# Performance work log

Hardware: AMD Instinct MI355X
Metric: run time of the kernel (lower is better)

## Reference

```python
"""One layer of a conditioned bidirectional hybrid encoder, applied to two request groups with shared weights.

Inputs: x_prompt (BATCH, SEQ, D_MODEL), x_sample (DEC_BATCH, DEC_SEQ, D_MODEL),
        c_prompt (BATCH, D_MODEL), c_sample (DEC_BATCH, D_MODEL), plus per-layer weights stacked on a leading DEPTH axis.
Outputs: (y_prompt (BATCH, SEQ, D_MODEL), y_sample (DEC_BATCH, DEC_SEQ, D_MODEL)).

Layer: adaLN(c) -> [RMSNorm, modulate] -> single combined input projection -> parallel branches
  A: dilated sliding-window attention (3 head groups, (window, dilation) = (128,1),(512,4),(2048,16), centred),
     group outputs merged per position by their softmax denominators, projected to D_MODEL
  B: short gated convolution y = W_out(B * conv3(C * h)), centred depthwise width-3 conv
  sigmoid-gated merge of the branches -> output projection -> gated residual
  then [RMSNorm, modulate] -> squared-ReLU MLP -> gated residual; final RMSNorm.
"""
import jax, jax.numpy as jnp
from jax import lax


D_MODEL = 1024
BATCH = 4
SEQ = 4096
DEPTH = 1
DEC_BATCH = 2
DEC_SEQ = 16384

HEAD_DIM = 64
HEADS_PER_GROUP = 8
DILATION_GROUPS = ((128, 1), (512, 4), (2048, 16))
N_GROUPS = 3
N_ATT_HEADS = N_GROUPS * HEADS_PER_GROUP
ATT_WIDTH = N_ATT_HEADS * HEAD_DIM
ATT_OUT_WIDTH = HEADS_PER_GROUP * HEAD_DIM
CONV_DIM = D_MODEL
CONV_WIDTH = 3
D_FF = 4 * D_MODEL
ROPE_THETA = 10000.0
EPS = 1e-6
NEG = -1e30
SPLIT_SIZES = (ATT_WIDTH, ATT_WIDTH, ATT_WIDTH, CONV_DIM, CONV_DIM, CONV_DIM, D_MODEL, D_MODEL)
IN_WIDTH = 3 * ATT_WIDTH + 3 * CONV_DIM + 2 * D_MODEL


def rms_norm(x, g):
    xf = x.astype(jnp.float32)
    y = xf * lax.rsqrt(jnp.mean(xf * xf, axis=-1, keepdims=True) + EPS)
    return (y * g.astype(jnp.float32)).astype(x.dtype)


def rope(x, pos):
    half = HEAD_DIM // 2
    inv = 1.0 / (ROPE_THETA ** (jnp.arange(half, dtype=jnp.float32) / half))
    ang = pos.astype(jnp.float32)[:, None] * inv[None, :]
    cos = jnp.cos(ang)[None, :, None, :]
    sin = jnp.sin(ang)[None, :, None, :]
    xf = x.astype(jnp.float32)
    x1, x2 = xf[..., :half], xf[..., half:]
    return jnp.concatenate([x1 * cos - x2 * sin, x2 * cos + x1 * sin], axis=-1).astype(x.dtype)


def banded_attention(q, k, v, half):
    n, L, H, hd = q.shape
    blk = half
    nb = -(-L // blk)
    pad = nb * blk - L
    qb = jnp.pad(q, ((0, 0), (0, pad), (0, 0), (0, 0))).reshape(n, nb, blk, H, hd)
    kp = jnp.pad(k, ((0, 0), (blk, pad + blk), (0, 0), (0, 0))).reshape(n, nb + 2, blk, H, hd)
    vp = jnp.pad(v, ((0, 0), (blk, pad + blk), (0, 0), (0, 0))).reshape(n, nb + 2, blk, H, hd)
    kb = jnp.concatenate([kp[:, :-2], kp[:, 1:-1], kp[:, 2:]], axis=2)
    vb = jnp.concatenate([vp[:, :-2], vp[:, 1:-1], vp[:, 2:]], axis=2)
    s = jnp.einsum("nbqhd,nbkhd->nbhqk", qb, kb, preferred_element_type=jnp.float32) * (hd ** -0.5)
    qpos = jnp.arange(nb)[:, None] * blk + jnp.arange(blk)[None, :]
    kpos = jnp.arange(nb)[:, None] * blk - blk + jnp.arange(3 * blk)[None, :]
    rel = kpos[:, None, :] - qpos[:, :, None]
    valid = (jnp.abs(rel) <= half) & (kpos[:, None, :] >= 0) & (kpos[:, None, :] < L)
    s = jnp.where(valid[None, :, None, :, :], s, NEG)
    m = jnp.max(s, axis=-1, keepdims=True)
    p = jnp.exp(s - m)
    den = jnp.sum(p, axis=-1)
    o = jnp.einsum("nbhqk,nbkhd->nbqhd", p.astype(v.dtype), vb, preferred_element_type=jnp.float32)
    den_t = jnp.transpose(den, (0, 1, 3, 2))
    o = o / den_t[..., None]
    lse = jnp.transpose(m[..., 0], (0, 1, 3, 2)) + jnp.log(den_t)
    o = o.reshape(n, nb * blk, H, hd)[:, :L]
    lse = lse.reshape(n, nb * blk, H)[:, :L]
    return o, lse


def dilated_group(q, k, v, window, dil):
    B, S, H, hd = q.shape
    L = S // dil
    half = window // (2 * dil)

    def to_res(t):
        return t.reshape(B, L, dil, H, hd).transpose(0, 2, 1, 3, 4).reshape(B * dil, L, H, hd)

    o, lse = banded_attention(to_res(q), to_res(k), to_res(v), half)
    o = o.reshape(B, dil, L, H, hd).transpose(0, 2, 1, 3, 4).reshape(B, S, H, hd)
    lse = lse.reshape(B, dil, L, H).transpose(0, 2, 1, 3).reshape(B, S, H)
    return o, lse


def token_mixer(xn, w_in, conv_w, conv_b, w_attn_out, w_conv_out, w_mix_out):
    B, S, _ = xn.shape
    proj = jnp.einsum("bsd,de->bse", xn, w_in)
    points = []
    acc = 0
    for sz in SPLIT_SIZES[:-1]:
        acc += sz
        points.append(acc)
    q, k, v, h, c_gate, b_gate, g_att, g_conv = jnp.split(proj, points, axis=-1)
    pos = jnp.arange(S)
    q = rope(q.reshape(B, S, N_ATT_HEADS, HEAD_DIM), pos)
    k = rope(k.reshape(B, S, N_ATT_HEADS, HEAD_DIM), pos)
    v = v.reshape(B, S, N_ATT_HEADS, HEAD_DIM)
    outs = []
    lses = []
    for gi, (window, dil) in enumerate(DILATION_GROUPS):
        lo, hi = gi * HEADS_PER_GROUP, (gi + 1) * HEADS_PER_GROUP
        o, lse = dilated_group(q[:, :, lo:hi], k[:, :, lo:hi], v[:, :, lo:hi], window, dil)
        outs.append(o)
        lses.append(lse)
    wts = jax.nn.softmax(jnp.stack(lses, axis=0), axis=0)
    att = jnp.sum(wts[..., None] * jnp.stack(outs, axis=0), axis=0)
    att = att.astype(xn.dtype).reshape(B, S, ATT_OUT_WIDTH)
    att = jnp.einsum("bse,ed->bsd", att, w_attn_out)
    u = c_gate * h
    r = CONV_WIDTH // 2
    up = jnp.pad(u, ((0, 0), (r, r), (0, 0)))
    conv = conv_b[None, None, :]
    for t in range(CONV_WIDTH):
        conv = conv + up[:, t:t + S] * conv_w[t][None, None, :]
    cv = jnp.einsum("bse,ed->bsd", b_gate * conv, w_conv_out)
    merged = jax.nn.sigmoid(g_att) * att + jax.nn.sigmoid(g_conv) * cv
    return jnp.einsum("bsd,de->bse", merged, w_mix_out)


def encoder(x, c, w_ada, b_ada, norm1_g, w_in, conv_w, conv_b, w_attn_out, w_conv_out,
            w_mix_out, norm2_g, w_mlp_in, w_mlp_out, final_norm_g):
    for l in range(DEPTH):
        mod = jnp.einsum("bd,de->be", jax.nn.silu(c), w_ada[l]) + b_ada[l]
        sh1, sc1, gt1, sh2, sc2, gt2 = jnp.split(mod, 6, axis=-1)
        xn = rms_norm(x, norm1_g[l]) * (1.0 + sc1[:, None, :]) + sh1[:, None, :]
        x = x + gt1[:, None, :] * token_mixer(xn, w_in[l], conv_w[l], conv_b[l], w_attn_out[l],
                                              w_conv_out[l], w_mix_out[l])
        xn = rms_norm(x, norm2_g[l]) * (1.0 + sc2[:, None, :]) + sh2[:, None, :]
        hdn = jnp.square(jax.nn.relu(jnp.einsum("bsd,df->bsf", xn, w_mlp_in[l])))
        x = x + gt2[:, None, :] * jnp.einsum("bsf,fd->bsd", hdn, w_mlp_out[l])
    return rms_norm(x, final_norm_g)


def setup_inputs(seed: int = 0) -> dict:
    key = jax.random.key(seed)
    ks = jax.random.split(key, 20)
    f32 = jnp.float32
    nrm = lambda k, shape, s: jax.random.normal(k, shape, f32) * s
    return {
        "x_prompt": nrm(ks[0], (BATCH, SEQ, D_MODEL), 1.0),
        "x_sample": nrm(ks[1], (DEC_BATCH, DEC_SEQ, D_MODEL), 1.0),
        "c_prompt": nrm(ks[2], (BATCH, D_MODEL), 1.0),
        "c_sample": nrm(ks[3], (DEC_BATCH, D_MODEL), 1.0),
        "w_ada": nrm(ks[4], (DEPTH, D_MODEL, 6 * D_MODEL), 0.5 * D_MODEL ** -0.5),
        "b_ada": nrm(ks[5], (DEPTH, 6 * D_MODEL), 0.02),
        "norm1_g": 1.0 + nrm(ks[6], (DEPTH, D_MODEL), 0.02),
        "w_in": nrm(ks[7], (DEPTH, D_MODEL, IN_WIDTH), D_MODEL ** -0.5),
        "conv_w": nrm(ks[8], (DEPTH, CONV_WIDTH, CONV_DIM), CONV_WIDTH ** -0.5),
        "conv_b": nrm(ks[9], (DEPTH, CONV_DIM), 0.02),
        "w_attn_out": nrm(ks[10], (DEPTH, ATT_OUT_WIDTH, D_MODEL), ATT_OUT_WIDTH ** -0.5),
        "w_conv_out": nrm(ks[11], (DEPTH, CONV_DIM, D_MODEL), CONV_DIM ** -0.5),
        "w_mix_out": nrm(ks[12], (DEPTH, D_MODEL, D_MODEL), D_MODEL ** -0.5),
        "norm2_g": 1.0 + nrm(ks[13], (DEPTH, D_MODEL), 0.02),
        "w_mlp_in": nrm(ks[14], (DEPTH, D_MODEL, D_FF), D_MODEL ** -0.5),
        "w_mlp_out": nrm(ks[15], (DEPTH, D_FF, D_MODEL), D_FF ** -0.5),
        "final_norm_g": 1.0 + nrm(ks[16], (D_MODEL,), 0.02),
    }


def reference(x_prompt, x_sample, c_prompt, c_sample, w_ada, b_ada, norm1_g, w_in, conv_w, conv_b,
              w_attn_out, w_conv_out, w_mix_out, norm2_g, w_mlp_in, w_mlp_out, final_norm_g):
    y_prompt = encoder(x_prompt, c_prompt, w_ada, b_ada, norm1_g, w_in, conv_w, conv_b, w_attn_out,
                       w_conv_out, w_mix_out, norm2_g, w_mlp_in, w_mlp_out, final_norm_g)
    y_sample = encoder(x_sample, c_sample, w_ada, b_ada, norm1_g, w_in, conv_w, conv_b, w_attn_out,
                       w_conv_out, w_mix_out, norm2_g, w_mlp_in, w_mlp_out, final_norm_g)
    return (y_prompt, y_sample)
```

## Files before the change

### kernel.hip

```cpp
#include <hip/hip_runtime.h>
#include <hip/hip_cooperative_groups.h>
#include <cstdio>
#include <cstdint>
namespace cg = cooperative_groups;
namespace pg8 {
#define PG8_LAS __attribute__((address_space(3)))
typedef unsigned short bf16_t;
typedef short bf16x8 __attribute__((ext_vector_type(8)));
typedef float f32x4 __attribute__((ext_vector_type(4)));
typedef unsigned u32x4 __attribute__((ext_vector_type(4)));
constexpr int BM = 256, BK = 64, HALF = 128, HTB = HALF * BK * 2  , STAGE_BYTES = 8 * HTB, NXCD = 8, WGM = 8;

__host__ __device__ __forceinline__ int lds_byte(int r, int c) { const int st = (r >> 4) * 2 + (c >> 5), rr = r & 15, cc = c & 31, ob = rr * 64 + cc * 2; return st * 1024 + (ob ^ (((ob >> 9) & 1) << 5)); }
__host__ __device__ __forceinline__ void stage_rc(int b, int& R, int& C) { const int st = b / 1024, sb = b % 1024, swz = sb ^ (((sb >> 9) & 1) << 5); R = (st >> 1) * 16 + swz / 64; C = (st & 1) * 32 + (swz % 64) / 2; }
__host__ __device__ __forceinline__ int perm32(int rho) { const int n = rho >> 4, i = rho & 15; return 8 * (i >> 2) + 4 * n + (i & 3); }

struct Unit { int pm, pn; };
struct Gemm { const bf16_t* A; const bf16_t* Bt; int M, N, K; };

struct StaticOrder {
    int nM, nN, nwg, G, c;
    __host__ __device__ void init(int M, int N, int G_, int c_) { nM = M / BM; nN = N / BM; nwg = nM * nN; G = G_; c = c_; }
    __host__ __device__ bool next(int i, Unit& u) const {
        const long L = (long)i * G + c; if (L >= nwg) return false;
// ... 118 lines not shown
#undef PG8_SA
#undef PG8_SB
#undef PG8_STAGE
#undef PG8_LDA
#undef PG8_LDB
#undef PG8_MMA
#undef PG8_WAIT_V
#undef PG8_WAIT_L
#undef PG8_BAR
#undef PG8_SCHED
}
}

#define GAS __attribute__((address_space(1)))
#define LAS __attribute__((address_space(3)))
typedef unsigned short bf16;
typedef unsigned v4u __attribute__((ext_vector_type(4)));
typedef unsigned v2u __attribute__((ext_vector_type(2)));
typedef float f32x4 __attribute__((ext_vector_type(4)));
constexpr int DM = 1024, MTOT = 49152, MC = 16384, NCHUNK = 3, NB = 6;
constexpr int NIN = 9728, DFF = 4096, QW = 1536, ATTO = 512;
constexpr float EPS = 1e-6f;
constexpr float QSCALE = 0.125f * 1.4426950408889634f;
constexpr int NWAVES = 8;
constexpr size_t MiB = 1u << 20;
constexpr size_t WS_MOD = 1 * MiB, WS_ROPE = 2 * MiB, WS_WIN = 6 * MiB, WS_WAO = 25 * MiB, WS_WCO = 26 * MiB, WS_WMO = 28 * MiB, WS_WMI = 30 * MiB, WS_WMO2 = 38 * MiB;
constexpr size_t WS_Q = 48 * MiB, WS_K = 96 * MiB, WS_V = 144 * MiB, WS_U = 192 * MiB, WS_BG = 224 * MiB, WS_GA = 256 * MiB, WS_GC = 288 * MiB;
constexpr size_t WS_ATT = 320 * MiB, WS_CVIN = 336 * MiB, WS_T1 = 368 * MiB, WS_MRG = 400 * MiB, WS_XN2 = 432 * MiB, WS_END = 464 * MiB;
constexpr size_t WS_LSE = 46 * MiB;
constexpr size_t WS_HDN = 48 * MiB;
constexpr int LDS_BYTES = 147456;

__device__ __forceinline__ unsigned pkbf(float lo, float hi) { unsigned r; asm volatile("v_cvt_pk_bf16_f32 %0, %1, %2" : "=v"(r) : "v"(lo), "v"(hi)); return r; }
__device__ __forceinline__ float bflo(unsigned u) { return __builtin_bit_cast(float, u << 16); }
__device__ __forceinline__ float bfhi(unsigned u) { return __builtin_bit_cast(float, u & 0xffff0000u); }
__device__ __forceinline__ float wave_sum(float v) {
#pragma unroll
    for (int o = 1; o < 64; o <<= 1) v += __shfl_xor(v, o);
    return v;
}
__device__ __forceinline__ float wave_max(float v) {
#pragma unroll
    for (int o = 1; o < 64; o <<= 1) v = fmaxf(v, __shfl_xor(v, o));
    return v;
}
__device__ __forceinline__ float sigmoidf_(float x) { return __builtin_amdgcn_rcpf(1.f + __expf(-x)); }
__device__ __forceinline__ void rowinfo(int chunk, int r, int& bi, int& s, int& S) { if (chunk == 0) { bi = r >> 12; s = r & 4095; S = 4096; } else { bi = 3 + chunk; s = r; S = 16384; } }

namespace pg8 {
struct EpiIn {
    static constexpr bool PERM = true, AFTER_DRAIN = false;
    int chunk; unsigned char* ws;
    __device__ __forceinline__ void operator()(const f32x4 (&acc)[2][2][4][2], const Unit& u, int wr, int wc, int fr, int fq) const {
        const int pn = u.pn; const int row0 = u.pm * BM + wr * 64 + fr;
        bf16_t* const Q = (bf16_t*)(ws + WS_Q); bf16_t* const K = (bf16_t*)(ws + WS_K); bf16_t* const V = (bf16_t*)(ws + WS_V); bf16_t* const U = (bf16_t*)(ws + WS_U);
        bf16_t* const BG = (bf16_t*)(ws + WS_BG); bf16_t* const GA = (bf16_t*)(ws + WS_GA); bf16_t* const GC = (bf16_t*)(ws + WS_GC); const float* const rope = (const float*)(ws + WS_ROPE);
        if (pn < 12) {
            bf16_t* base = (pn < 6) ? Q : K; const int hd = 4 * (pn < 6 ? pn : pn - 6) + wc; const float sc = (pn < 6) ? QSCALE : 1.f;
#pragma unroll
            for (int ai = 0; ai < 2; ++ai)
#pragma unroll
                for (int m = 0; m < 4; ++m) {
                    const int row = row0 + ai * HALF + m * 16; const int s = (chunk == 0) ? (row & 4095) : row;
                    const f32x4* rp = (const f32x4*)(rope + (size_t)s * 64 + 16 * fq);
                    const f32x4 c0 = rp[0], c1 = rp[1], c2 = rp[2], c3 = rp[3];
                    const f32x4 a0 = acc[ai][0][m][0], a1 = acc[ai][0][m][1], b0 = acc[ai][1][m][0], b1 = acc[ai][1][m][1];
                    u32x4 w1, w2;
                    w1.x = cvt_pk_bf16((a0[0] * c0[0] - b0[0] * c0[1]) * sc, (a0[1] * c0[2] - b0[1] * c0[3]) * sc);
                    w1.y = cvt_pk_bf16((a0[2] * c1[0] - b0[2] * c1[1]) * sc, (a0[3] * c1[2] - b0[3] * c1[3]) * sc);
                    w1.z = cvt_pk_bf16((a1[0] * c2[0] - b1[0] * c2[1]) * sc, (a1[1] * c2[2] - b1[1] * c2[3]) * sc);
                    w1.w = cvt_pk_bf16((a1[2] * c3[0] - b1[2] * c3[1]) * sc, (a1[3] * c3[2] - b1[3] * c3[3]) * sc);
                    w2.x = cvt_pk_bf16((b0[0] * c0[0] + a0[0] * c0[1]) * sc, (b0[1] * c0[2] + a0[1] * c0[3]) * sc);
                    w2.y = cvt_pk_bf16((b0[2] * c1[0] + a0[2] * c1[1]) * sc, (b0[3] * c1[2] + a0[3] * c1[3]) * sc);
                    w2.z = cvt_pk_bf16((b1[0] * c2[0] + a1[0] * c2[1]) * sc, (b1[1] * c2[2] + a1[1] * c2[3]) * sc);
                    w2.w = cvt_pk_bf16((b1[2] * c3[0] + a1[2] * c3[1]) * sc, (b1[3] * c3[2] + a1[3] * c3[3]) * sc);
                    bf16_t* p = base + (size_t)row * 1536 + hd * 64 + 8 * fq;
                    *(u32x4*)p = w1; *(u32x4*)(p + 32) = w2;
                }
        } else if (pn < 18) {
#pragma unroll
            for (int ai = 0; ai < 2; ++ai)
#pragma unroll
                for (int m = 0; m < 4; ++m)
#pragma unroll
                    for (int bj = 0; bj < 2; ++bj) {
                        const int row = row0 + ai * HALF + m * 16; const f32x4 v0 = acc[ai][bj][m][0], v1 = acc[ai][bj][m][1];
                        u32x4 w; w.x = cvt_pk_bf16(v0[0], v0[1]); w.y = cvt_pk_bf16(v0[2], v0[3]); w.z = cvt_pk_bf16(v1[0], v1[1]); w.w = cvt_pk_bf16(v1[2], v1[3]);
                        *(u32x4*)(V + (size_t)row * 1536 + (pn - 12) * 256 + bj * HALF + wc * 32 + 8 * fq) = w;
                    }
        } else if (pn < 26) {
#pragma unroll
            for (int ai = 0; ai < 2; ++ai)
#pragma unroll
                for (int m = 0; m < 4; ++m) {
                    const int row = row0 + ai * HALF + m * 16; const f32x4 v0 = acc[ai][0][m][0] * acc[ai][1][m][0], v1 = acc[ai][0][m][1] * acc[ai][1][m][1];
                    u32x4 w; w.x = cvt_pk_bf16(v0[0], v0[1]); w.y = cvt_pk_bf16(v0[2], v0[3]); w.z = cvt_pk_bf16(v1[0], v1[1]); w.w = cvt_pk_bf16(v1[2], v1[3]);
                    *(u32x4*)(U + (size_t)row * 1024 + (pn - 18) * 128 + wc * 32 + 8 * fq) = w;
                }
        } else {
            bf16_t* base = (pn < 30) ? BG : (pn < 34) ? GA : GC; const int ct = (pn < 30) ? pn - 26 : (pn < 34) ? pn - 30 : pn - 34; const bool sg = pn >= 30;
#pragma unroll
            for (int ai = 0; ai < 2; ++ai)
#pragma unroll
                for (int m = 0; m < 4; ++m)
#pragma unroll
                    for (int bj = 0; bj < 2; ++bj) {
                        const int row = row0 + ai * HALF + m * 16; f32x4 v0 = acc[ai][bj][m][0], v1 = acc[ai][bj][m][1];
                        if (sg) {
#pragma unroll
                            for (int e = 0; e < 4; ++e) { v0[e] = sigmoidf_(v0[e]); v1[e] = sigmoidf_(v1[e]); } }
                        u32x4 w; w.x = cvt_pk_bf16(v0[0], v0[1]); w.y = cvt_pk_bf16(v0[2], v0[3]); w.z = cvt_pk_bf16(v1[0], v1[1]); w.w = cvt_pk_bf16(v1[2], v1[3]);
                        *(u32x4*)(base + (size_t)row * 1024 + ct * 256 + bj * HALF + wc * 32 + 8 * fq) = w;
                    }
        }
    }
};
template <int MODE> struct EpiGate {
    static constexpr bool PERM = true, AFTER_DRAIN = false;
    bf16_t* O; const bf16_t* G; const bf16_t* ADD; int ldc;
    __device__ __forceinline__ void operator()(const f32x4 (&acc)[2][2][4][2], const Unit& u, int wr, int wc, int fr, int fq) const {
        const int row0 = u.pm * BM + wr * 64 + fr, col0 = u.pn * BM + wc * 32 + 8 * fq;
#pragma unroll
        for (int ai = 0; ai < 2; ++ai)
#pragma unroll
            for (int m = 0; m < 4; ++m)
#pragma unroll
                for (int bj = 0; bj < 2; ++bj) {
                    const size_t idx = (size_t)(row0 + ai * HALF + m * 16) * ldc + col0 + bj * HALF;
                    f32x4 v0 = acc[ai][bj][m][0], v1 = acc[ai][bj][m][1];
                    if (MODE == 2) {
#pragma unroll
                        for (int e = 0; e < 4; ++e) { const float a = fmaxf(v0[e], 0.f), b = fmaxf(v1[e], 0.f); v0[e] = a * a; v1[e] = b * b; }
                    } else {
                        const u32x4 g = *(const u32x4*)(G + idx);
                        v0[0] *= bflo(g.x); v0[1] *= bfhi(g.x); v0[2] *= bflo(g.y); v0[3] *= bfhi(g.y); v1[0] *= bflo(g.z); v1[1] *= bfhi(g.z); v1[2] *= bflo(g.w); v1[3] *= bfhi(g.w);
                        if (MODE == 1) { const u32x4 t = *(const u32x4*)(ADD + idx);
                            v0[0] += bflo(t.x); v0[1] += bfhi(t.x); v0[2] += bflo(t.y); v0[3] += bfhi(t.y); v1[0] += bflo(t.z); v1[1] += bfhi(t.z); v1[2] += bflo(t.w); v1[3] += bfhi(t.w); }
                    }
                    u32x4 w; w.x = cvt_pk_bf16(v0[0], v0[1]); w.y = cvt_pk_bf16(v0[2], v0[3]); w.z = cvt_pk_bf16(v1[0], v1[1]); w.w = cvt_pk_bf16(v1[2], v1[3]);
                    *(u32x4*)(O + idx) = w;
                }
    }
};
struct EpiRes {
    static constexpr bool PERM = false, AFTER_DRAIN = false;
    const float* base; float* out; const float* gt0; int chunk;
    __device__ __forceinline__ void operator()(const f32x4 (&acc)[2][2][4][2], const Unit& u, int wr, int wc, int fr, int fq) const {
        const int row0 = u.pm * BM + wr * 64 + fr, col0 = u.pn * BM + wc * 32 + 4 * fq;
        const int bi = (chunk == 0) ? ((u.pm * BM) >> 12) : 3 + chunk;
        const float* gt = gt0 + bi * 6144;
#pragma unroll
        for (int bj = 0; bj < 2; ++bj)
#pragma unroll
            for (int n = 0; n < 2; ++n) {
                const int col = col0 + bj * HALF + n * 16; const f32x4 g = *(const f32x4*)(gt + col);
#pragma unroll
                for (int ai = 0; ai < 2; ++ai)
#pragma unroll
                    for (int m = 0; m < 4; ++m) { const size_t idx = (size_t)(row0 + ai * HALF + m * 16) * 1024 + col;
                        const f32x4 b = *(const f32x4*)(base + idx); *(f32x4*)(out + idx) = b + g * acc[ai][bj][m][n]; }
            }
    }
};
}

struct Args { const float* in[17]; float* out; unsigned char* ws; int ph_lo, ph_hi; };

__device__ __forceinline__ int win_dst_row(int n0) {
    if (n0 < 3072) { const int tile = n0 >> 8, sb = (n0 >> 5) & 7, hd = sb >> 1, half = sb & 1; return (tile << 8) + ((4 * half + hd) << 5); }
    if (n0 < 4608) return n0;
    if (n0 < 5632) { const int o = n0 - 4608; return (18 + (o >> 7)) * 256 + (o & 127); }
    if (n0 < 6656) { const int o = n0 - 5632; return (18 + (o >> 7)) * 256 + 128 + (o & 127); }
    return n0;
}
__device__ __forceinline__ void p0_transpose_item(const float* W, int K, int N, bf16* WT, bool remap, LAS float* scr, int item, int lane) {
    const int nblk = N / 32, kb = item / nblk, nb = item % nblk, k0 = 64 * kb, n0 = 32 * nb;
    const int d0 = remap ? win_dst_row(n0) : n0;
#pragma unroll 8
    for (int i = 0; i < 32; ++i) { const int kk = 2 * i + (lane >> 5); scr[kk * 33 + (lane & 31)] = W[(size_t)(k0 + kk) * N + n0 + (lane & 31)]; }
    asm volatile("s_waitcnt lgkmcnt(0)" ::: "memory");
    const int c = lane & 7;
#pragma unroll
    for (int j = 0; j < 4; ++j) { const int n = (lane >> 3) + 8 * j; const LAS float* s = scr + (8 * c) * 33 + n;
        v4u o; o.x = pkbf(s[0 * 33], s[1 * 33]); o.y = pkbf(s[2 * 33], s[3 * 33]); o.z = pkbf(s[4 * 33], s[5 * 33]); o.w = pkbf(s[6 * 33], s[7 * 33]);
        *(v4u*)(WT + (size_t)(d0 + n) * K + k0 + 8 * c) = o; }
    asm volatile("s_waitcnt lgkmcnt(0)" ::: "memory");
}
__device__ __forceinline__ void norm_row_bf16(const float* xrow, bf16* orow, const float* g, const float* sc, const float* sh, int lane) {
    const f32x4* xr = (const f32x4*)xrow + lane; f32x4 v[4]; float s = 0.f;
#pragma unroll
    for (int j = 0; j < 4; ++j) { v[j] = xr[64 * j]; s += (v[j].x * v[j].x + v[j].y * v[j].y) + (v[j].z * v[j].z + v[j].w * v[j].w); }
    const float rstd = 1.f / sqrtf(wave_sum(s) * (1.f / 1024.f) + EPS);
    unsigned long long* o8 = (unsigned long long*)orow + lane;
#pragma unroll
    for (int j = 0; j < 4; ++j) {
        const f32x4 gg = ((const f32x4*)g)[lane + 64 * j], cc = ((const f32x4*)sc)[lane + 64 * j], hh = ((const f32x4*)sh)[lane + 64 * j];
        const f32x4 y = v[j] * rstd * gg * (cc + 1.0f) + hh;
        o8[64 * j] = (unsigned long long)pkbf(y.x, y.y) | ((unsigned long long)pkbf(y.z, y.w) << 32);
    }
}
__device__ __forceinline__ void norm_row_f32(float* xrow, const float* g, int lane) {
    f32x4* xr = (f32x4*)xrow + lane; f32x4 v[4]; float s = 0.f;
#pragma unroll
    for (int j = 0; j < 4; ++j) { v[j] = xr[64 * j]; s += (v[j].x * v[j].x + v[j].y * v[j].y) + (v[j].z * v[j].z + v[j].w * v[j].w); }
    const float rstd = 1.f / sqrtf(wave_sum(s) * (1.f / 1024.f) + EPS);
#pragma unroll
    for (int j = 0; j < 4; ++j) { const f32x4 gg = ((const f32x4*)g)[lane + 64 * j]; xr[64 * j] = v[j] * rstd * gg; }
}

typedef short bf16x8_t __attribute__((ext_vector_type(8)));
typedef short s16x4_t __attribute__((ext_vector_type(4)));
typedef float f32x16_t __attribute__((ext_vector_type(16)));
constexpr int AT_V = 49152;
__device__ __forceinline__ int crow_(int r, int hi) { return (r & 3) + 8 * (r >> 2) + 4 * hi; }
__device__ __forceinline__ s16x4_t vtr_(LAS const unsigned char* p) { return __builtin_bit_cast(s16x4_t, __builtin_amdgcn_ds_read_tr16_b64_v4i16((LAS s16x4_t*)p)); }
__device__ __forceinline__ void attn_unit(LAS unsigned char* L, unsigned char* ws, int chunk, int u, int lane, int wave) {
    const int S = (chunk == 0) ? 4096 : 16384, upb = S >> 8;
    const int j = u % upb, bh = u / upb, head = bh % 24, b = bh / 24;
    const int dsh = 2 * (head >> 3), Ls = S >> dsh, nqb = Ls >> 8;
    const int rho = j / nqb, qb = j % nqb, l0 = qb << 8, rb = b * 4096 + rho;
    const bf16* Qh = (const bf16*)(ws + WS_Q) + head * 64; const bf16* Kh = (const bf16*)(ws + WS_K) + head * 64; const bf16* Vh = (const bf16*)(ws + WS_V) + head * 64;
    const int r32 = lane & 31, hi = lane >> 5;
    v4u kv[6], vv[6];
    const int g8 = lane >> 3, i8 = lane & 7;
    const int kkl = wave * 8 + i8, kch = g8;
    const int vkl = wave * 8 + 2 * (g8 >> 1) + (i8 >> 2), vch = 4 * (g8 & 1) + (i8 & 3);
#pragma unroll
    for (int p = 0; p < 6; ++p) {
        const int lk = l0 - 64 + p * 64 + kkl; kv[p] = (v4u){0u, 0u, 0u, 0u};
        if (lk >= 0 && lk < Ls) kv[p] = *(const v4u*)(Kh + (size_t)(rb + (lk << dsh)) * QW + kch * 8);
        const int lv = l0 - 64 + p * 64 + vkl; vv[p] = (v4u){0u, 0u, 0u, 0u};
        if (lv >= 0 && lv < Ls) vv[p] = *(const v4u*)(Vh + (size_t)(rb + (lv << dsh)) * QW + vch * 8);
    }
    const int lq = l0 + 32 * wave + r32; const size_t qrow = (size_t)(rb + (lq << dsh));
    bf16x8_t qr[4];
#pragma unroll
    for (int d0 = 0; d0 < 4; ++d0) qr[d0] = *(const bf16x8_t*)(Qh + qrow * QW + 16 * d0 + 8 * hi);
#pragma unroll
    for (int p = 0; p < 6; ++p) {
        *(LAS v4u*)(L + (kch * 384 + p * 64 + kkl) * 16) = kv[p];
        *(LAS v4u*)(L + AT_V + (vch >> 2) * 24576 + (p * 64 + vkl) * 64 + (vch & 3) * 16) = vv[p];
    }
    __syncthreads();
    f32x16_t p[5];
#pragma unroll
    for (int kb = 0; kb < 5; ++kb) {
        f32x16_t a = {0.f, 0.f, 0.f, 0.f, 0.f, 0.f, 0.f, 0.f, 0.f, 0.f, 0.f, 0.f, 0.f, 0.f, 0.f, 0.f};
#pragma unroll
        for (int d0 = 0; d0 < 4; ++d0) { const bf16x8_t kf = *(LAS const bf16x8_t*)(L + (2 * d0 + hi) * 6144 + (32 * wave + 32 * kb + r32) * 16);
            a = __builtin_amdgcn_mfma_f32_32x32x16_bf16(kf, qr[d0], a, 0, 0, 0); }
        p[kb] = a;
    }
#pragma unroll
    for (int r = 0; r < 16; ++r) { const int cr = crow_(r, hi); if (cr < r32) p[0][r] = -INFINITY; if (cr > r32) p[4][r] = -INFINITY; }
    const int kbase = l0 + 32 * wave - 64;
    if (kbase < 0 || kbase + 160 > Ls) {
#pragma unroll
        for (int kb = 0; kb < 5; ++kb)
#pragma unroll
            for (int r = 0; r < 16; ++r) { const int lk = kbase + 32 * kb + crow_(r, hi); if (lk < 0 || lk >= Ls) p[kb][r] = -INFINITY; }
    }
    float mx = -INFINITY;
#pragma unroll
    for (int kb = 0; kb < 5; ++kb)
#pragma unroll
        for (int r = 0; r < 16; ++r) mx = fmaxf(mx, p[kb][r]);
    mx = fmaxf(mx, __shfl_xor(mx, 32));
    float lsum = 0.f;
#pragma unroll
    for (int kb = 0; kb < 5; ++kb)
#pragma unroll
        for (int r = 0; r < 16; ++r) { const float e = __builtin_amdgcn_exp2f(p[kb][r] - mx); p[kb][r] = e; lsum += e; }
    lsum += __shfl_xor(lsum, 32);
    f32x16_t ot[2];
    ot[0] = (f32x16_t){0.f, 0.f, 0.f, 0.f, 0.f, 0.f, 0.f, 0.f, 0.f, 0.f, 0.f, 0.f, 0.f, 0.f, 0.f, 0.f}; ot[1] = ot[0];
    LAS const unsigned char* vbase = L + AT_V + ((lane >> 4) & 1) * 32 + (lane & 3) * 8 + (4 * hi + ((lane & 15) >> 2)) * 64 + (32 * wave) * 64;
#pragma unroll
    for (int kb = 0; kb < 5; ++kb)
#pragma unroll
        for (int ks = 0; ks < 2; ++ks) {
            v4u pw; pw.x = pkbf(p[kb][8 * ks + 0], p[kb][8 * ks + 1]); pw.y = pkbf(p[kb][8 * ks + 2], p[kb][8 * ks + 3]); pw.z = pkbf(p[kb][8 * ks + 4], p[kb][8 * ks + 5]); pw.w = pkbf(p[kb][8 * ks + 6], p[kb][8 * ks + 7]);
            const bf16x8_t pf = __builtin_bit_cast(bf16x8_t, pw);
#pragma unroll
            for (int c = 0; c < 2; ++c) {
                LAS const unsigned char* vp = vbase + c * 24576 + (32 * kb + 16 * ks) * 64;
                const s16x4_t lo4 = vtr_(vp), hi4 = vtr_(vp + 8 * 64);
                const bf16x8_t vf = (bf16x8_t){lo4[0], lo4[1], lo4[2], lo4[3], hi4[0], hi4[1], hi4[2], hi4[3]};
                ot[c] = __builtin_amdgcn_mfma_f32_32x32x16_bf16(vf, pf, ot[c], 0, 0, 0);
            }
        }
    const float inv = 1.f / lsum;
    bf16* Oh = (bf16*)(ws + WS_Q) + head * 64 + qrow * QW;
#pragma unroll
    for (int c = 0; c < 2; ++c)
#pragma unroll
        for (int r4 = 0; r4 < 4; ++r4) {
            v2u w; w.x = pkbf(ot[c][4 * r4 + 0] * inv, ot[c][4 * r4 + 1] * inv); w.y = pkbf(ot[c][4 * r4 + 2] * inv, ot[c][4 * r4 + 3] * inv);
            *(v2u*)(Oh + 32 * c + 8 * r4 + 4 * hi) = w;
        }
    if (hi == 0) ((float*)(ws + WS_LSE))[qrow * 24 + head] = mx + __builtin_amdgcn_logf(lsum);
    __syncthreads();
}

constexpr int NPHASE = 2 + 8 * NCHUNK + 1;
typedef __attribute__((address_space(4))) const unsigned char kconst_t;
__device__ __forceinline__ const float* inptr(int i) { kconst_t* kp = (kconst_t*)__builtin_amdgcn_kernarg_segment_ptr(); asm volatile("" : "+s"(kp)); return *(const float* const __attribute__((address_space(4)))*)(kp + 8 * i); }
__device__ __forceinline__ int opq(int v) { asm volatile("" : "+s"(v)); return v; }
__device__ __forceinline__ unsigned char* wsptr() { kconst_t* kp = (kconst_t*)__builtin_amdgcn_kernarg_segment_ptr(); asm volatile("" : "+s"(kp)); return *(unsigned char* const __attribute__((address_space(4)))*)(kp + 8 * 18); }
__device__ __forceinline__ float* outptr() { kconst_t* kp = (kconst_t*)__builtin_amdgcn_kernarg_segment_ptr(); asm volatile("" : "+s"(kp)); return *(float* const __attribute__((address_space(4)))*)(kp + 8 * 17); }
__global__ void __launch_bounds__(NWAVES * 64, 2) mk_fwd(Args args) {
    extern __shared__ __attribute__((aligned(16))) unsigned char lds[];
    cg::grid_group grid = cg::this_grid();
    LAS unsigned char* L = (LAS unsigned char*)lds;
    const int tid = threadIdx.x, lane = tid & 63, wave = __builtin_amdgcn_readfirstlane(tid >> 6);
    const int G = gridDim.x, bx = blockIdx.x;
    const int gw = bx * NWAVES + wave, NGW = G * NWAVES;
    const int lo = args.ph_lo, hi = args.ph_hi;
#define IN(k) (lo <= (k) && (k) < hi)
#define SEAM(k) do { if (IN(k) && IN((k) + 1)) grid.sync(); } while (0)

    if (IN(0)) {
        unsigned char* ws = wsptr();
        LAS float* scr = (LAS float*)(L + wave * 16384);
        constexpr int I_IN = 16 * (NIN / 32), I_AO = 8 * 32, I_CO = 16 * 32, I_MO = 16 * 32, I_MI = 16 * 128, I_MO2 = 64 * 32;
        constexpr int NITEMS = I_IN + I_AO + I_CO + I_MO + I_MI + I_MO2;
        for (int it = gw; it < NITEMS; it += NGW) {
            int r = it;
            if (r < I_IN) { p0_transpose_item(inptr(7), 1024, NIN, (bf16*)(ws + WS_WIN), true, scr, r, lane); continue; } r -= I_IN;
            if (r < I_AO) { p0_transpose_item(inptr(10), 512, 1024, (bf16*)(ws + WS_WAO), false, scr, r, lane); continue; } r -= I_AO;
            if (r < I_CO) { p0_transpose_item(inptr(11), 1024, 1024, (bf16*)(ws + WS_WCO), false, scr, r, lane); continue; } r -= I_CO;
            if (r < I_MO) { p0_transpose_item(inptr(12), 1024, 1024, (bf16*)(ws + WS_WMO), false, scr, r, lane); continue; } r -= I_MO;
            if (r < I_MI) { p0_transpose_item(inptr(14), 1024, 4096, (bf16*)(ws + WS_WMI), false, scr, r, lane); continue; } r -= I_MI;
            p0_transpose_item(inptr(15), 4096, 1024, (bf16*)(ws + WS_WMO2), false, scr, r, lane);
        }
        float* rope = (float*)(ws + WS_ROPE);
        for (int i = bx * 512 + tid; i < 16384 * 32; i += G * 512) {
            const int s = i >> 5, j = i & 31;
            const double inv = exp(-(double)j * (9.210340371976184 / 32.0));
            const double rev = (double)s * inv * 0.15915494309189535;
            const float fr = (float)(rev - rint(rev));
            float2 cs; cs.x = __builtin_amdgcn_cosf(fr); cs.y = __builtin_amdgcn_sinf(fr);
            ((float2*)rope)[i] = cs;
        }
        __syncthreads();
        LAS float* red = (LAS float*)L;
        const float *c_p = inptr(2), *c_s = inptr(3), *w_ada = inptr(4), *b_ada = inptr(5); float* mod = (float*)(ws + WS_MOD);
        for (int item = bx; item < 96; item += G) {
            const int e = item * 64 + lane; float a[NB];
#pragma unroll
            for (int b = 0; b < NB; ++b) a[b] = 0.f;
#pragma unroll 4
            for (int k = 128 * wave; k < 128 * wave + 128; ++k) {
                const float wv = w_ada[(size_t)k * 6144 + e];
#pragma unroll
                for (int b = 0; b < NB; ++b) { const float cv = (b < 4) ? c_p[b * 1024 + k] : c_s[(b - 4) * 1024 + k]; a[b] += (cv * sigmoidf_(cv)) * wv; }
            }
#pragma unroll
            for (int b = 0; b < NB; ++b) red[(wave * NB + b) * 64 + lane] = a[b];
            __syncthreads();
            if (wave < NB) { float t = b_ada[e];
#pragma unroll
                for (int w = 0; w < 8; ++w) t += red[(w * NB + wave) * 64 + lane];
                mod[wave * 6144 + e] = t; }
            __syncthreads();
        }
    }
    SEAM(0);
    if (IN(1)) {
        unsigned char* ws = wsptr(); float* out = outptr(); const float* mod = (const float*)(ws + WS_MOD);
        const float *x0 = inptr(0), *x1 = inptr(1), *g1 = inptr(6);
        for (int m = gw; m < MTOT; m += NGW) {
            const int chunk = m >> 14, r = m & (MC - 1); int bi, s, S; rowinfo(chunk, r, bi, s, S);
            const float* xrow = (m < MC) ? x0 + (size_t)m * DM : x1 + (size_t)(m - MC) * DM;
            bf16* xn = (bf16*)(out + (size_t)chunk * MC * DM) + (size_t)r * DM;
            norm_row_bf16(xrow, xn, g1, mod + bi * 6144 + 1024, mod + bi * 6144, lane);
        }
    }
    SEAM(1);
#pragma nounroll
    for (int chunk = 0; chunk < NCHUNK; ++chunk) {
        const int pb = 2 + 8 * chunk;
        if (IN(pb + 0)) {
            unsigned char* ws = wsptr(); float* outc = outptr() + (size_t)chunk * MC * DM;
            pg8::Gemm g{(const pg8::bf16_t*)outc, (const bf16*)(ws + WS_WIN), MC, NIN, DM}; pg8::StaticOrder S; S.init(MC, NIN, opq(G), opq(bx));
            pg8::EpiIn E{chunk, ws};
            pg8::gemm_phase<pg8::EpiIn, pg8::StaticOrder, true, true>(L, g, S, E);
        }
        SEAM(pb + 0);
        if (IN(pb + 1)) {
            unsigned char* ws = wsptr(); int tid_o = tid, lane_o = lane, gw_o = gw; asm volatile("" : "+v"(tid_o), "+v"(lane_o), "+s"(gw_o));
            const bf16 *Ub = (const bf16*)(ws + WS_U), *BGb = (const bf16*)(ws + WS_BG); bf16* CVb = (bf16*)(ws + WS_CVIN);
            const float *conv_w = inptr(8), *conv_b = inptr(9);
            for (int i = bx * 512 + tid_o; i < MC * 128; i += G * 512) {
                const int r = i >> 7, c8 = (i & 127) * 8; int bi, s, S; rowinfo(chunk, r, bi, s, S);
                const v4u uc = *(const v4u*)(Ub + (size_t)r * 1024 + c8);
                v4u up = {0u, 0u, 0u, 0u}, un = {0u, 0u, 0u, 0u};
                if (s > 0) up = *(const v4u*)(Ub + (size_t)(r - 1) * 1024 + c8);
                if (s < S - 1) un = *(const v4u*)(Ub + (size_t)(r + 1) * 1024 + c8);
                const v4u bg = *(const v4u*)(BGb + (size_t)r * 1024 + c8);
                const f32x4 w0a = *(const f32x4*)(conv_w + c8), w0b = *(const f32x4*)(conv_w + c8 + 4);
                const f32x4 w1a = *(const f32x4*)(conv_w + 1024 + c8), w1b = *(const f32x4*)(conv_w + 1024 + c8 + 4);
                const f32x4 w2a = *(const f32x4*)(conv_w + 2048 + c8), w2b = *(const f32x4*)(conv_w + 2048 + c8 + 4);
                const f32x4 cba = *(const f32x4*)(conv_b + c8), cbb = *(const f32x4*)(conv_b + c8 + 4);
                float y[8];
#define CV1(e, UP, UC, UN, BGV, W0, W1, W2, CB) y[e] = (BGV) * ((CB) + (UP) * (W0) + (UC) * (W1) + (UN) * (W2))
                CV1(0, bflo(up.x), bflo(uc.x), bflo(un.x), bflo(bg.x), w0a[0], w1a[0], w2a[0], cba[0]);
                CV1(1, bfhi(up.x), bfhi(uc.x), bfhi(un.x), bfhi(bg.x), w0a[1], w1a[1], w2a[1], cba[1]);
                CV1(2, bflo(up.y), bflo(uc.y), bflo(un.y), bflo(bg.y), w0a[2], w1a[2], w2a[2], cba[2]);
                CV1(3, bfhi(up.y), bfhi(uc.y), bfhi(un.y), bfhi(bg.y), w0a[3], w1a[3], w2a[3], cba[3]);
                CV1(4, bflo(up.z), bflo(uc.z), bflo(un.z), bflo(bg.z), w0b[0], w1b[0], w2b[0], cbb[0]);
                CV1(5, bfhi(up.z), bfhi(uc.z), bfhi(un.z), bfhi(bg.z), w0b[1], w1b[1], w2b[1], cbb[1]);
                CV1(6, bflo(up.w), bflo(uc.w), bflo(un.w), bflo(bg.w), w0b[2], w1b[2], w2b[2], cbb[2]);
                CV1(7, bfhi(up.w), bfhi(uc.w), bfhi(un.w), bfhi(bg.w), w0b[3], w1b[3], w2b[3], cbb[3]);
#undef CV1
                v4u o; o.x = pkbf(y[0], y[1]); o.y = pkbf(y[2], y[3]); o.z = pkbf(y[4], y[5]); o.w = pkbf(y[6], y[7]);
                *(v4u*)(CVb + (size_t)r * 1024 + c8) = o;
            }
            __syncthreads();
            for (int u = opq(bx); u < 1536; u += G) attn_unit(L, ws, chunk, u, lane_o, wave);
        }
        SEAM(pb + 1);
        if (IN(pb + 2)) {
            unsigned char* ws = wsptr(); int tid_o = tid; asm volatile("" : "+v"(tid_o));
            const float* LSE = (const float*)(ws + WS_LSE); const bf16* Ob = (const bf16*)(ws + WS_Q); bf16* ATTb = (bf16*)(ws + WS_ATT);
            for (int i = bx * 512 + tid_o; i < MC * 64; i += G * 512) {
                const int row = i >> 6, hh = (i >> 3) & 7, c8 = i & 7;
                const float l0 = LSE[row * 24 + hh], l1 = LSE[row * 24 + 8 + hh], l2 = LSE[row * 24 + 16 + hh];
                const float mx = fmaxf(l0, fmaxf(l1, l2));
                float w0 = __builtin_amdgcn_exp2f(l0 - mx), w1 = __builtin_amdgcn_exp2f(l1 - mx), w2 = __builtin_amdgcn_exp2f(l2 - mx);
                const float inv = 1.f / (w0 + w1 + w2); w0 *= inv; w1 *= inv; w2 *= inv;
                const bf16* op = Ob + (size_t)row * QW + hh * 64 + c8 * 8;
                const v4u a = *(const v4u*)op, bq = *(const v4u*)(op + 512), c = *(const v4u*)(op + 1024);
                v4u o;
                o.x = pkbf(w0 * bflo(a.x) + w1 * bflo(bq.x) + w2 * bflo(c.x), w0 * bfhi(a.x) + w1 * bfhi(bq.x) + w2 * bfhi(c.x));
                o.y = pkbf(w0 * bflo(a.y) + w1 * bflo(bq.y) + w2 * bflo(c.y), w0 * bfhi(a.y) + w1 * bfhi(bq.y) + w2 * bfhi(c.y));
                o.z = pkbf(w0 * bflo(a.z) + w1 * bflo(bq.z) + w2 * bflo(c.z), w0 * bfhi(a.z) + w1 * bfhi(bq.z) + w2 * bfhi(c.z));
                o.w = pkbf(w0 * bflo(a.w) + w1 * bflo(bq.w) + w2 * bflo(c.w), w0 * bfhi(a.w) + w1 * bfhi(bq.w) + w2 * bfhi(c.w));
                *(v4u*)(ATTb + (size_t)row * ATTO + hh * 64 + c8 * 8) = o;
            }
            pg8::Gemm g{(const bf16*)(ws + WS_CVIN), (const bf16*)(ws + WS_WCO), MC, DM, DM}; pg8::StaticOrder S; S.init(MC, DM, opq(G), opq(bx));
            pg8::EpiGate<0> E{(bf16*)(ws + WS_T1), (const bf16*)(ws + WS_GC), nullptr, 1024};
            pg8::gemm_phase<pg8::EpiGate<0>, pg8::StaticOrder, true, true>(L, g, S, E);
        }
        SEAM(pb + 2);
        if (IN(pb + 3)) {
            unsigned char* ws = wsptr();
            pg8::Gemm g{(const bf16*)(ws + WS_ATT), (const bf16*)(ws + WS_WAO), MC, DM, ATTO}; pg8::StaticOrder S; S.init(MC, DM, opq(G), opq(bx));
            pg8::EpiGate<1> E{(bf16*)(ws + WS_MRG), (const bf16*)(ws + WS_GA), (const bf16*)(ws + WS_T1), 1024};
            pg8::gemm_phase<pg8::EpiGate<1>, pg8::StaticOrder, true, true>(L, g, S, E);
        }
        SEAM(pb + 3);
        if (IN(pb + 4)) {
            unsigned char* ws = wsptr(); float* outc = outptr() + (size_t)chunk * MC * DM;
            const float* xc = (chunk == 0) ? inptr(0) : inptr(1) + (size_t)(chunk - 1) * MC * DM;
            pg8::Gemm g{(const bf16*)(ws + WS_MRG), (const bf16*)(ws + WS_WMO), MC, DM, DM}; pg8::StaticOrder S; S.init(MC, DM, opq(G), opq(bx));
            pg8::EpiRes E{xc, outc, (const float*)(ws + WS_MOD) + 2048, chunk};
            pg8::gemm_phase<pg8::EpiRes, pg8::StaticOrder, true, true>(L, g, S, E);
        }
        SEAM(pb + 4);
        if (IN(pb + 5)) {
            int lane_o = lane, gw_o = gw; asm volatile("" : "+v"(lane_o), "+s"(gw_o));
            unsigned char* ws = wsptr(); float* outc = outptr() + (size_t)chunk * MC * DM; const float* mod = (const float*)(ws + WS_MOD); const float* g2 = inptr(13);
            bf16* XN2b = (bf16*)(ws + WS_XN2);
            for (int r = gw_o; r < MC; r += NGW) { int bi, s, S; rowinfo(chunk, r, bi, s, S);
                norm_row_bf16(outc + (size_t)r * DM, XN2b + (size_t)r * DM, g2, mod + bi * 6144 + 4096, mod + bi * 6144 + 3072, lane_o); }
        }
        SEAM(pb + 5);
        if (IN(pb + 6)) {
            unsigned char* ws = wsptr();
            pg8::Gemm g{(const bf16*)(ws + WS_XN2), (const bf16*)(ws + WS_WMI), MC, DFF, DM}; pg8::StaticOrder S; S.init(MC, DFF, opq(G), opq(bx));
            pg8::EpiGate<2> E{(bf16*)(ws + WS_HDN), nullptr, nullptr, DFF};
            pg8::gemm_phase<pg8::EpiGate<2>, pg8::StaticOrder, true, true>(L, g, S, E);
        }
        SEAM(pb + 6);
        if (IN(pb + 7)) {
            unsigned char* ws = wsptr(); float* outc = outptr() + (size_t)chunk * MC * DM;
            pg8::Gemm g{(const bf16*)(ws + WS_HDN), (const bf16*)(ws + WS_WMO2), MC, DM, DFF}; pg8::StaticOrder S; S.init(MC, DM, opq(G), opq(bx));
            pg8::EpiRes E{outc, outc, (const float*)(ws + WS_MOD) + 5120, chunk};
            pg8::gemm_phase<pg8::EpiRes, pg8::StaticOrder, true, true>(L, g, S, E);
        }
        SEAM(pb + 7);
    }
    if (IN(NPHASE - 1)) {
        float* out = outptr(); const float* gf = inptr(16);
        for (int m = gw; m < MTOT; m += NGW) norm_row_f32(out + (size_t)m * DM, gf, lane);
    }
#undef IN
#undef SEAM
}

#ifndef MK_N_LAUNCHES
#define MK_N_LAUNCHES 1
#endif
extern "C" void kernel_launch(void* const* d_in, const int* in_sizes, int n_in, void* d_out, int out_size, void* d_ws, size_t ws_size, hipStream_t stream) {
    static int grid = 0;
    if (grid == 0) {
        if (n_in != 17 || out_size != MTOT * DM || ws_size < WS_END) { fprintf(stderr, "kernel_launch: unexpected shapes (n_in %d out %d ws %zu)\n", n_in, out_size, ws_size); grid = -1; return; }
        int dev = 0, cus = 0, per_cu = 0;
        if (hipGetDevice(&dev) != hipSuccess || hipDeviceGetAttribute(&cus, hipDeviceAttributeMultiprocessorCount, dev) != hipSuccess) { grid = -1; return; }
        if (hipFuncSetAttribute((const void*)mk_fwd, hipFuncAttributeMaxDynamicSharedMemorySize, LDS_BYTES) != hipSuccess) { fprintf(stderr, "kernel_launch: hipFuncSetAttribute failed\n"); grid = -1; return; }
        if (hipOccupancyMaxActiveBlocksPerMultiprocessor(&per_cu, (const void*)mk_fwd, NWAVES * 64, LDS_BYTES) != hipSuccess || per_cu < 1) { fprintf(stderr, "kernel_launch: occupancy query says %d\n", per_cu); (void)hipGetLastError(); per_cu = 1; }
        if (per_cu > 1) per_cu = 1;
        grid = cus * per_cu;
    }
    if (grid < 0) return;
    Args a{};
    for (int i = 0; i < 17; ++i) a.in[i] = (const float*)d_in[i];
    a.out = (float*)d_out; a.ws = (unsigned char*)d_ws;
    if (MK_N_LAUNCHES == 1) {
        a.ph_lo = 0; a.ph_hi = NPHASE;
        void* kargs[] = {&a};
        hipError_t e = hipLaunchCooperativeKernel((const void*)mk_fwd, dim3(grid), dim3(NWAVES * 64), kargs, LDS_BYTES, stream);
        if (e != hipSuccess) fprintf(stderr, "cooperative launch failed: %s (grid %d)\n", hipGetErrorString(e), grid);
    } else {
        for (int p = 0; p < NPHASE; ++p) { a.ph_lo = p; a.ph_hi = p + 1; hipLaunchKernelGGL(mk_fwd, dim3(grid), dim3(NWAVES * 64), LDS_BYTES, stream, a); }
    }
}
```

Baseline: 3.331 ms.

## Replace cooperative grid.sync with hierarchical per-XCD atomic barrier

Adds a two-level barrier. Blocks first count up on a per-XCD counter, and one leader per XCD then joins a top-level counter, replacing grid.sync at every phase seam except the first. The aim is to cut the cost of the many grid-wide syncs by keeping most atomic traffic local to each XCD. It also adds a workspace memset before each launch and PROBE loop macros that default to one iteration. The risks are the extra memset launch and spin-wait correctness: a timeout path breaks out of the wait without being synchronised.

```diff
diff --git a/kernel.hip b/kernel.hip
--- a/kernel.hip
+++ b/kernel.hip
@@ -444,6 +444,74 @@
     __syncthreads();
 }
 
+#define XB_TMO      128
+#define XB_XCNT(j)  (256  + 64 * (j))
+#define XB_XSUB(j)  (1280 + 64 * (j))
+#define XB_XGEN(j)  (2304 + 64 * (j))
+#define XB_TOP      3328
+#define XB_TOPGEN   3392
+#define XCD_BAR_WORDS 3456
+#define XB_SPIN_CAP (1u << 18)
+
+__device__ __forceinline__ unsigned xb_ld(unsigned* p)              { return __hip_atomic_load(p, __ATOMIC_RELAXED, __HIP_MEMORY_SCOPE_AGENT); }
+__device__ __forceinline__ unsigned xb_add(unsigned* p, unsigned v) { return __hip_atomic_fetch_add(p, v, __ATOMIC_RELAXED, __HIP_MEMORY_SCOPE_AGENT); }
+__device__ __forceinline__ unsigned xb_xcc_id() { return (unsigned)__builtin_amdgcn_s_getreg((3 << 11) | 20) & 0xFu; }
+#define XB_SPIN(cond, bar) do { unsigned _sp = 0; while (cond) { __builtin_amdgcn_s_sleep(1); \
+    if ((++_sp & 255u) == 0u) { if (xb_ld(&(bar)[XB_TMO])) break; if (_sp > XB_SPIN_CAP) { atomicAdd(&(bar)[XB_TMO], 1u); break; } } } } while (0)
+
+struct XcdBarrier {
+    unsigned* bar; unsigned x;
+    volatile LAS unsigned* st;
+};
+
+__device__ __forceinline__ XcdBarrier xcd_barrier_post(unsigned* bar, volatile LAS unsigned* st) {
+    XcdBarrier b; b.bar = bar; b.x = xb_xcc_id(); b.st = st;
+    if (threadIdx.x == 0) (void)xb_add(&bar[XB_XCNT(b.x)], 1u);
+    return b;
+}
+__device__ __forceinline__ void xcd_barrier_complete(unsigned* bar, unsigned x, unsigned& nloc, unsigned& nx) {
+    const unsigned G = gridDim.x * gridDim.y * gridDim.z;
+    unsigned sum, cnt, mine, sp = 0u;
+    for (;;) {
+        sum = 0u; cnt = 0u; mine = 0u;
+#pragma unroll
+        for (unsigned j = 0; j < 16; ++j) { const unsigned c = xb_ld(&bar[XB_XCNT(j)]); sum += c; cnt += (c > 0u) ? 1u : 0u; mine = (j == x) ? c : mine; }
+        if (sum == G) break;
+        __builtin_amdgcn_s_sleep(1);
+        if ((++sp & 255u) == 0u) { if (xb_ld(&bar[XB_TMO])) break; if (sp > XB_SPIN_CAP) { atomicAdd(&bar[XB_TMO], 1u); break; } }
+    }
+    nloc = mine > 0u ? mine : 1u; nx = cnt > 0u ? cnt : 1u;
+}
+
+__device__ __forceinline__ void xcd_barrier(const XcdBarrier& b) {
+    asm volatile("s_waitcnt vmcnt(0)" ::: "memory");
+    __syncthreads();
+    if (threadIdx.x == 0) {
+        unsigned* bar = b.bar;
+        __builtin_amdgcn_s_waitcnt(0);
+        unsigned nloc = b.st[0], nx = b.st[1];
+        if (nloc == 0u) { xcd_barrier_complete(bar, b.x, nloc, nx); b.st[0] = nloc; b.st[1] = nx; }
+        const unsigned old = xb_add(&bar[XB_XSUB(b.x)], 1u);
+        const unsigned gen = old / nloc;
+        if (old + 1u == (gen + 1u) * nloc) {
+            __builtin_amdgcn_fence(__ATOMIC_RELEASE, "agent");
+            asm volatile("s_waitcnt vmcnt(0)" ::: "memory");
+            const unsigned og = xb_add(&bar[XB_TOP], 1u);
+            const unsigned tg = og / nx;
+            if (og + 1u == (tg + 1u) * nx) xb_add(&bar[XB_TOPGEN], 1u);
+            else XB_SPIN(xb_ld(&bar[XB_TOPGEN]) == tg, bar);
+            __builtin_amdgcn_fence(__ATOMIC_ACQUIRE, "agent");
+            xb_add(&bar[XB_XGEN(b.x)], 1u);
+            asm volatile("s_waitcnt vmcnt(0)" ::: "memory");
+        } else {
+            XB_SPIN(xb_ld(&bar[XB_XGEN(b.x)]) == gen, bar);
+            __builtin_amdgcn_fence(__ATOMIC_ACQUIRE, "agent");
+            asm volatile("s_waitcnt vmcnt(0)" ::: "memory");
+        }
+    }
+    __syncthreads();
+}
+
 constexpr int NPHASE = 2 + 8 * NCHUNK + 1;
 typedef __attribute__((address_space(4))) const unsigned char kconst_t;
 __device__ __forceinline__ const float* inptr(int i) { kconst_t* kp = (kconst_t*)__builtin_amdgcn_kernarg_segment_ptr(); asm volatile("" : "+s"(kp)); return *(const float* const __attribute__((address_space(4)))*)(kp + 8 * i); }
@@ -458,8 +526,21 @@
     const int G = gridDim.x, bx = blockIdx.x;
     const int gw = bx * NWAVES + wave, NGW = G * NWAVES;
     const int lo = args.ph_lo, hi = args.ph_hi;
+    volatile LAS unsigned* MISC = (volatile LAS unsigned*)(L + 131072 + 320);
+    if (tid < 32) MISC[tid] = 0u;
+    __syncthreads();
+    XcdBarrier bar = xcd_barrier_post((unsigned*)wsptr() + 4096, MISC + 8);
 #define IN(k) (lo <= (k) && (k) < hi)
-#define SEAM(k) do { if (IN(k) && IN((k) + 1)) grid.sync(); } while (0)
+#ifndef PROBE_SYNC
+#define PROBE_SYNC 1
+#endif
+#ifndef PROBE_P1
+#define PROBE_P1 1
+#endif
+#ifndef PROBE_P4
+#define PROBE_P4 1
+#endif
+#define SEAM(k) do { if (IN(k) && IN((k) + 1)) { if ((k) == 0) grid.sync(); else xcd_barrier(bar); } } while (0)
 
     if (IN(0)) {
         unsigned char* ws = wsptr();
@@ -526,7 +607,7 @@
             unsigned char* ws = wsptr(); float* outc = outptr() + (size_t)chunk * MC * DM;
             pg8::Gemm g{(const pg8::bf16_t*)outc, (const bf16*)(ws + WS_WIN), MC, NIN, DM}; pg8::StaticOrder S; S.init(MC, NIN, opq(G), opq(bx));
             pg8::EpiIn E{chunk, ws};
-            pg8::gemm_phase<pg8::EpiIn, pg8::StaticOrder, true, true>(L, g, S, E);
+            for (int q_ = 0; q_ < PROBE_P1; ++q_) pg8::gemm_phase<pg8::EpiIn, pg8::StaticOrder, true, true>(L, g, S, E);
         }
         SEAM(pb + 0);
         if (IN(pb + 1)) {
@@ -612,7 +693,7 @@
             unsigned char* ws = wsptr();
             pg8::Gemm g{(const bf16*)(ws + WS_XN2), (const bf16*)(ws + WS_WMI), MC, DFF, DM}; pg8::StaticOrder S; S.init(MC, DFF, opq(G), opq(bx));
             pg8::EpiGate<2> E{(bf16*)(ws + WS_HDN), nullptr, nullptr, DFF};
-            pg8::gemm_phase<pg8::EpiGate<2>, pg8::StaticOrder, true, true>(L, g, S, E);
+            for (int q_ = 0; q_ < PROBE_P4; ++q_) pg8::gemm_phase<pg8::EpiGate<2>, pg8::StaticOrder, true, true>(L, g, S, E);
         }
         SEAM(pb + 6);
         if (IN(pb + 7)) {
@@ -649,6 +730,7 @@
     Args a{};
     for (int i = 0; i < 17; ++i) a.in[i] = (const float*)d_in[i];
     a.out = (float*)d_out; a.ws = (unsigned char*)d_ws;
+    if (hipMemsetAsync(d_ws, 0, 65536, stream) != hipSuccess) { fprintf(stderr, "kernel_launch: memset failed\n"); return; }
     if (MK_N_LAUNCHES == 1) {
         a.ph_lo = 0; a.ph_hi = NPHASE;
         void* kargs[] = {&a};
```

Measured after the change: 2.734 ms. 1.22x faster.
